# Kernel optimization log

Hardware: AMD Instinct MI355X
Metric: run time of the kernel (lower is better)

## Reference

```python
"""Hybrid streaming-encoder trunk: 4 interleaved residual layers.

Layer i uses token mixer (i mod 2):
  0 -> chunked spatial-gating MLP (gMLP SGU, 128-position causal blocks, 16 channel groups)
  1 -> RWKV-7 time mixing (token shift, data-dependent decay, generalized delta-rule state)
Every layer is followed by a gated ConvFFN channel mixer (causal depthwise conv, width 3).
Pre-RMSNorm before every sub-layer, plain residual adds, one final RMSNorm.

Input  x: (BATCH, SEQ, D_MODEL) float32
Output  : (BATCH, SEQ, D_MODEL)
"""
import jax, jax.numpy as jnp
from jax import lax

D_MODEL = 1024
BATCH = 8
SEQ = 4096
DEPTH = 4

CHUNK = 64
N_MIXERS = 2
N_A_LAYERS = (DEPTH + 1) // 2
N_B_LAYERS = DEPTH // 2

SGU_CHUNK = 2 * CHUNK
SGU_HALF = D_MODEL
SGU_GROUPS = 16
SGU_GROUP_DIM = SGU_HALF // SGU_GROUPS

RWKV_HEAD_DIM = 64
RWKV_HEADS = D_MODEL // RWKV_HEAD_DIM
DECAY_LORA = 64
AAA_LORA = 64
GATE_LORA = 160
GN_EPS = 64e-5
N_SHIFT_MIX = 6

FFN_DIM = 2816
CONV_WIDTH = 3
RMS_EPS = 1e-6


def rms_norm(x, g):
    xf = x.astype(jnp.float32)
    y = xf * lax.rsqrt(jnp.mean(xf * xf, axis=-1, keepdims=True) + RMS_EPS)
    return (y * g.astype(jnp.float32)).astype(x.dtype)


def sgu_mixer(h, w_in, b_in, g_v, w_s, b_s, w_out):
    """gMLP spatial gating: out = (u * (W_s v + b)) W_out, W_s lower-triangular per 128-block."""
    B, S, _ = h.shape
    z = jax.nn.gelu(h @ w_in + b_in, approximate=False)
    u, v = jnp.split(z, 2, axis=-1)
    v = rms_norm(v, g_v)
    n_blk = S // SGU_CHUNK
    v = v.reshape(B, n_blk, SGU_CHUNK, SGU_GROUPS, SGU_GROUP_DIM)
    causal = jnp.tril(jnp.ones((SGU_CHUNK, SGU_CHUNK), dtype=bool))
    w_causal = jnp.where(causal[None], w_s, 0)
    v = jnp.einsum('gts,bnsgc->bntgc', w_causal, v) + b_s.T[None, None, :, :, None]
    y = u * v.reshape(B, S, SGU_HALF)
    return y @ w_out


def token_shift(x):
    return jnp.pad(x, ((0, 0), (1, 0), (0, 0)))[:, :-1]


def wkv7_scan(r, w, k, v, a, b):
    """S_t = S_{t-1} diag(w_t) + (S_{t-1} a_t) b_t^T + v_t k_t^T ; y_t = S_t r_t.
    All inputs (B,S,H,N) float32; state (B,H,N_v,N_k)."""
    B, S, H, N = r.shape

    def step(state, inp):
        r_t, w_t, k_t, v_t, a_t, b_t = inp
        sa = jnp.einsum('bhvk,bhk->bhv', state, a_t)
        state = (state * w_t[:, :, None, :]
                 + sa[..., None] * b_t[:, :, None, :]
                 + v_t[..., None] * k_t[:, :, None, :])
        y_t = jnp.einsum('bhvk,bhk->bhv', state, r_t)
        return state, y_t

    xs = tuple(jnp.swapaxes(t, 0, 1) for t in (r, w, k, v, a, b))
    s0 = jnp.zeros((B, H, N, N), jnp.float32)
    _, ys = lax.scan(step, s0, xs)
    return jnp.swapaxes(ys, 0, 1)


def rwkv7_mixer(h, mu, w_r, w_k, w_v, w_o, w0, w1, w2, a0, a1, a2,
                g1, g2, k_k, k_a, r_k, ln_w, ln_b):
    B, S, D = h.shape
    H, N = RWKV_HEADS, RWKV_HEAD_DIM
    f32 = jnp.float32
    xx = token_shift(h) - h
    xr = h + xx * mu[0]
    xw = h + xx * mu[1]
    xk = h + xx * mu[2]
    xv = h + xx * mu[3]
    xa = h + xx * mu[4]
    xg = h + xx * mu[5]
    r = xr @ w_r
    k = xk @ w_k
    v = xv @ w_v
    w = -jax.nn.softplus(-(w0 + jnp.tanh(xw @ w1) @ w2)) - 0.5
    a = jax.nn.sigmoid(a0 + (xa @ a1) @ a2)
    g = jax.nn.sigmoid(xg @ g1) @ g2

    def heads(t):
        return t.reshape(B, S, H, N).astype(f32)

    kk = heads(k * k_k)
    kk = kk * lax.rsqrt(jnp.maximum(jnp.sum(kk * kk, -1, keepdims=True), 1e-24))
    k = k * (1 + (a - 1) * k_a)
    r_h, k_h, v_h, a_h = heads(r), heads(k), heads(v), heads(a)
    decay = jnp.exp(-jnp.exp(heads(w)))
    y = wkv7_scan(r_h, decay, k_h, v_h, -kk, kk * a_h)
    mean = jnp.mean(y, -1, keepdims=True)
    var = jnp.mean(jnp.square(y - mean), -1, keepdims=True)
    y = ((y - mean) * lax.rsqrt(var + GN_EPS)).reshape(B, S, D)
    y = y * ln_w.astype(f32) + ln_b.astype(f32)
    bonus = jnp.sum(r_h * k_h * r_k.astype(f32), -1, keepdims=True) * v_h
    y = (y + bonus.reshape(B, S, D)).astype(h.dtype)
    return (y * g) @ w_o


def conv_ffn(h, w_up, conv_w, conv_b, w_down):
    """Gated MLP with causal depthwise conv (width 3) between up-projection and activation."""
    S = h.shape[1]
    z = h @ w_up
    zp = jnp.pad(z, ((0, 0), (CONV_WIDTH - 1, 0), (0, 0)))
    z = sum(zp[:, j:j + S] * conv_w[j] for j in range(CONV_WIDTH)) + conv_b
    gate, val = jnp.split(z, 2, axis=-1)
    return (jax.nn.silu(gate) * val) @ w_down


def setup_inputs(seed: int = 0) -> dict:
    key = jax.random.key(seed)
    ks = iter(jax.random.split(key, 40))
    f32 = jnp.float32

    def nrm(shape, scale):
        return jax.random.normal(next(ks), shape, f32) * scale

    def gain(shape):
        return 1.0 + 0.05 * jax.random.normal(next(ks), shape, f32)

    D, NA, NB = D_MODEL, N_A_LAYERS, N_B_LAYERS
    H2, F2 = 2 * SGU_HALF, 2 * FFN_DIM
    return {
        "x": nrm((BATCH, SEQ, D), 1.0),
        "norm_mix_g": gain((DEPTH, D)),
        "norm_ffn_g": gain((DEPTH, D)),
        "norm_final_g": gain((D,)),
        "sgu_w_in": nrm((NA, D, H2), D ** -0.5),
        "sgu_b_in": nrm((NA, H2), 0.02),
        "sgu_g_v": gain((NA, SGU_HALF)),
        "sgu_w_s": nrm((NA, SGU_GROUPS, SGU_CHUNK, SGU_CHUNK), 0.5 * SGU_CHUNK ** -0.5),
        "sgu_b_s": gain((NA, SGU_GROUPS, SGU_CHUNK)),
        "sgu_w_out": nrm((NA, SGU_HALF, D), SGU_HALF ** -0.5),
        "rwkv_mu": jax.random.uniform(next(ks), (NB, N_SHIFT_MIX, D), f32),
        "rwkv_w_r": nrm((NB, D, D), D ** -0.5),
        "rwkv_w_k": nrm((NB, D, D), D ** -0.5),
        "rwkv_w_v": nrm((NB, D, D), D ** -0.5),
        "rwkv_w_o": nrm((NB, D, D), D ** -0.5),
        "rwkv_w0": jax.random.uniform(next(ks), (NB, D), f32, minval=-6.0, maxval=-1.0),
        "rwkv_w1": nrm((NB, D, DECAY_LORA), 0.1 * D ** -0.5),
        "rwkv_w2": nrm((NB, DECAY_LORA, D), 0.1 * DECAY_LORA ** -0.5),
        "rwkv_a0": nrm((NB, D), 0.1),
        "rwkv_a1": nrm((NB, D, AAA_LORA), 0.1 * D ** -0.5),
        "rwkv_a2": nrm((NB, AAA_LORA, D), 0.1 * AAA_LORA ** -0.5),
        "rwkv_g1": nrm((NB, D, GATE_LORA), D ** -0.5),
        "rwkv_g2": nrm((NB, GATE_LORA, D), GATE_LORA ** -0.5),
        "rwkv_k_k": 0.85 + 0.05 * jax.random.normal(next(ks), (NB, D), f32),
        "rwkv_k_a": gain((NB, D)),
        "rwkv_r_k": nrm((NB, RWKV_HEADS, RWKV_HEAD_DIM), 0.1),
        "rwkv_ln_w": gain((NB, D)),
        "rwkv_ln_b": nrm((NB, D), 0.02),
        "ffn_w_up": nrm((DEPTH, D, F2), D ** -0.5),
        "ffn_conv_w": nrm((DEPTH, CONV_WIDTH, F2), CONV_WIDTH ** -0.5),
        "ffn_conv_b": nrm((DEPTH, F2), 0.02),
        "ffn_w_down": nrm((DEPTH, FFN_DIM, D), FFN_DIM ** -0.5),
    }


def reference(x, norm_mix_g, norm_ffn_g, norm_final_g,
              sgu_w_in, sgu_b_in, sgu_g_v, sgu_w_s, sgu_b_s, sgu_w_out,
              rwkv_mu, rwkv_w_r, rwkv_w_k, rwkv_w_v, rwkv_w_o,
              rwkv_w0, rwkv_w1, rwkv_w2, rwkv_a0, rwkv_a1, rwkv_a2,
              rwkv_g1, rwkv_g2, rwkv_k_k, rwkv_k_a, rwkv_r_k, rwkv_ln_w, rwkv_ln_b,
              ffn_w_up, ffn_conv_w, ffn_conv_b, ffn_w_down):
    h = x
    for i in range(DEPTH):
        hn = rms_norm(h, norm_mix_g[i])
        j = i // N_MIXERS
        if i % N_MIXERS == 0:
            h = h + sgu_mixer(hn, sgu_w_in[j], sgu_b_in[j], sgu_g_v[j],
                              sgu_w_s[j], sgu_b_s[j], sgu_w_out[j])
        else:
            h = h + rwkv7_mixer(hn, rwkv_mu[j], rwkv_w_r[j], rwkv_w_k[j], rwkv_w_v[j], rwkv_w_o[j],
                                rwkv_w0[j], rwkv_w1[j], rwkv_w2[j],
                                rwkv_a0[j], rwkv_a1[j], rwkv_a2[j],
                                rwkv_g1[j], rwkv_g2[j], rwkv_k_k[j], rwkv_k_a[j], rwkv_r_k[j],
                                rwkv_ln_w[j], rwkv_ln_b[j])
        h = h + conv_ffn(rms_norm(h, norm_ffn_g[i]), ffn_w_up[i], ffn_conv_w[i],
                         ffn_conv_b[i], ffn_w_down[i])
    return rms_norm(h, norm_final_g)
```

## Files before the change

### kernel.hip

```cpp
#include <hip/hip_runtime.h>
#include <hip/hip_cooperative_groups.h>
#include <cstdio>
#include <cstdint>
#include <cmath>
namespace cg = cooperative_groups;
#ifndef MK_PROBE
#define MK_PROBE 0
#endif
#ifndef MK_PROBE_SEL
#define MK_PROBE_SEL 0
#endif
namespace pg8 {
#define PG8_LAS __attribute__((address_space(3)))
typedef unsigned short bf16_t;
typedef short bf16x8 __attribute__((ext_vector_type(8)));
typedef float f32x4 __attribute__((ext_vector_type(4)));
typedef float f32x2 __attribute__((ext_vector_type(2)));
typedef unsigned u32x4 __attribute__((ext_vector_type(4)));
typedef unsigned u32x2 __attribute__((ext_vector_type(2)));
constexpr int BM = 256, BK = 64, HALF = 128, HTB = HALF * BK * 2  , STAGE_BYTES = 8 * HTB, NXCD = 8, WGM = 8;

__host__ __device__ __forceinline__ int lds_byte(int r, int c) { const int st = (r >> 4) * 2 + (c >> 5), rr = r & 15, cc = c & 31, ob = rr * 64 + cc * 2; return st * 1024 + (ob ^ (((ob >> 9) & 1) << 5)); }
__host__ __device__ __forceinline__ void stage_rc(int b, int& R, int& C) { const int st = b / 1024, sb = b % 1024, swz = sb ^ (((sb >> 9) & 1) << 5); R = (st >> 1) * 16 + swz / 64; C = (st & 1) * 32 + (swz % 64) / 2; }
__host__ __device__ __forceinline__ int perm32(int rho) { const int n = rho >> 4, i = rho & 15; return 8 * (i >> 2) + 4 * n + (i & 3); }

struct Unit { int pm, pn; };
struct Gemm { const bf16_t* A; const bf16_t* Bt; int M, N, K, lda; };

struct StaticOrder {
    int nM, nN, nwg, G, c;
    __host__ __device__ void init(int nM_, int N, int G_, int c_) { nM = nM_; nN = N / BM; nwg = nM * nN; G = G_; c = c_; }
    __host__ __device__ bool next(int i, Unit& u) const {
        const long L = (long)i * G + c; if (L >= nwg) return false;
        int wgid = (int)L; { const int q = nwg / NXCD, r = nwg % NXCD, xcd = wgid % NXCD, off = wgid / NXCD; wgid = (xcd < r ? xcd * (q + 1) : r * (q + 1) + (xcd - r) * q) + off; }
        const int nig = WGM * nN, gid = wgid / nig, fm = gid * WGM, gsz = (nM - fm) < WGM ? (nM - fm) : WGM;
        u.pm = fm + ((wgid % nig) % gsz); u.pn = (wgid % nig) / gsz; return true;
    }
};

__device__ __forceinline__ unsigned cvt_pk_bf16(float lo, float hi) { unsigned r; asm volatile("v_cvt_pk_bf16_f32 %0, %1, %2" : "=v"(r) : "v"(lo), "v"(hi)); return r; }
__device__ __forceinline__ f32x2 gelu_pk(f32x2 v) {
    const f32x2 av = __builtin_elementwise_abs(v), d = av * 0.2316418882f + 1.0f;
    f32x2 t; t.x = __builtin_amdgcn_rcpf(d.x); t.y = __builtin_amdgcn_rcpf(d.y);
    f32x2 q = t * 0.5307027145f + (-0.7265760135f); q = q * t + 0.7107068705f; q = q * t + (-0.142248368f); q = q * t + 0.127414796f; q = q * t;
    const f32x2 s = (v * v) * (-0.72134752044f);
    f32x2 e; e.x = __builtin_amdgcn_exp2f(s.x); e.y = __builtin_amdgcn_exp2f(s.y);
    const f32x2 m = v * (q * e), r = v - m;
    f32x2 o; o.x = v.x < 0.f ? m.x : r.x; o.y = v.y < 0.f ? m.y : r.y; return o;
}

template <class Epi, class Sched, int AMAP, bool KDBL, bool ALIGN_EPI>
__device__ __forceinline__ void gemm_phase(PG8_LAS unsigned char* lds, const int tid, const Gemm g, const Sched& S, const Epi& E) {
    const int wid = __builtin_amdgcn_readfirstlane(tid >> 6), lane = tid & 63, wr = wid >> 2, wc = wid & 3, fr = lane & 15, fq = lane >> 4;
    const int K = g.K, nt = K / BK, lda = g.lda;
    unsigned voffA[2], voffB[2];
#pragma unroll
    for (int i = 0; i < 2; ++i) { int R, C; stage_rc(tid * 16 + i * 8192, R, C); const int Rb = Epi::PERM ? ((R & ~31) + perm32(R & 31)) : R;
        const int Ra = (AMAP == 2) ? (R - 2 * (R >> 6)) : R;
        voffA[i] = (unsigned)(Ra * lda + C) * 2u; voffB[i] = (unsigned)(Rb * K + C) * 2u; }
    const size_t kstep = (size_t)(BK * 2);
    const size_t hstepA = (size_t)((AMAP == 2) ? 124 : HALF) * lda * 2;
    const size_t hstepB = (size_t)HALF * K * 2;
    const size_t tstepB = 2 * hstepB;
    const size_t rowA = (size_t)lda * 2;
    const unsigned ldsw = (unsigned)wid * 1024u;
    const int aoff = lds_byte(wr * 64 + fr, fq * 8), boff = lds_byte(wc * 32 + fr, fq * 8);
#define PG8_ABASE(pm) ((const char*)g.A + (AMAP == 1 ? (size_t)(((pm) >> 4) * 4104 + 8 + ((pm) & 15) * 256) * rowA : (AMAP == 2 ? (size_t)(pm) * 248 * rowA : (size_t)(pm) * 256 * rowA)))
#define PG8_KA(base, t) (KDBL ? ((base) + (size_t)((t) & 15) * kstep - (size_t)((t) >> 4) * rowA) : ((base) + (size_t)(t) * kstep))
#define PG8_SA(b, h) (((b) * 2 + (h)) * HTB)
#define PG8_SB(b, h) ((4 + (b) * 2 + (h)) * HTB)
#define PG8_STAGE(bufoff, gbase, voff) do { _Pragma("unroll") for (int _i = 0; _i < 2; ++_i) \
        __builtin_amdgcn_global_load_lds((const unsigned*)((const char*)(gbase) + (voff)[_i]), (PG8_LAS unsigned*)(lds + (bufoff) + ldsw + _i * 8192), 16, 0, 0); } while (0)
#define PG8_LDA(dst, b, h) do { _Pragma("unroll") for (int m = 0; m < 4; ++m) _Pragma("unroll") for (int k = 0; k < 2; ++k) dst[m][k] = *(const PG8_LAS bf16x8*)(lds + PG8_SA(b, h) + aoff + m * 2048 + k * 1024); } while (0)
#define PG8_LDB(dst, b, h) do { _Pragma("unroll") for (int n = 0; n < 2; ++n) _Pragma("unroll") for (int k = 0; k < 2; ++k) dst[n][k] = *(const PG8_LAS bf16x8*)(lds + PG8_SB(b, h) + boff + n * 2048 + k * 1024); } while (0)
#define PG8_MMA(ai, bj, At, Bt) do { __builtin_amdgcn_s_setprio(1); _Pragma("unroll") for (int m = 0; m < 4; ++m) _Pragma("unroll") for (int n = 0; n < 2; ++n) _Pragma("unroll") for (int k = 0; k < 2; ++k) \
        acc[ai][bj][m][n] = __builtin_amdgcn_mfma_f32_16x16x32_bf16(Bt[n][k], At[m][k], acc[ai][bj][m][n], 0, 0, 0); __builtin_amdgcn_s_setprio(0); } while (0)
#define PG8_WAIT_V(n) asm volatile("s_waitcnt vmcnt(" #n ")" ::: "memory")
#define PG8_WAIT_L(n) asm volatile("s_waitcnt lgkmcnt(" #n ")" ::: "memory")
#define PG8_BAR __builtin_amdgcn_s_barrier()
#define PG8_SCHED __builtin_amdgcn_sched_barrier(0)
    Unit cur, nxt; int ui = 0;
    if (!S.next(0, cur)) return;
    f32x4 acc[2][2][4][2];
#pragma unroll
    for (int a = 0; a < 2; ++a)
#pragma unroll
        for (int b = 0; b < 2; ++b)
#pragma unroll
            for (int m = 0; m < 4; ++m)
#pragma unroll
                for (int n = 0; n < 2; ++n) acc[a][b][m][n] = (f32x4){0.f, 0.f, 0.f, 0.f};
    bf16x8 At[4][2], B0[2][2], B1[2][2];
    const char* cA = PG8_ABASE(cur.pm); const char* cB = (const char*)g.Bt + (size_t)cur.pn * tstepB;
    {
        const char* cA1 = PG8_KA(cA, 1);
        PG8_STAGE(PG8_SB(0, 0), cB, voffB); PG8_STAGE(PG8_SB(0, 1), cB + hstepB, voffB); PG8_STAGE(PG8_SA(0, 0), cA, voffA); PG8_STAGE(PG8_SA(0, 1), cA + hstepA, voffA);
        if (wr == 1) PG8_BAR;
        PG8_WAIT_V(2); PG8_BAR;
        PG8_STAGE(PG8_SB(1, 0), cB + kstep, voffB); PG8_STAGE(PG8_SA(1, 0), cA1, voffA); PG8_STAGE(PG8_SB(1, 1), cB + hstepB + kstep, voffB);
        PG8_WAIT_V(6); PG8_BAR;
    }
    for (;;) {
        const bool has_next = S.next(ui + 1, nxt);
        const char* nA = has_next ? PG8_ABASE(nxt.pm) : cA; const char* nB = has_next ? (const char*)g.Bt + (size_t)nxt.pn * tstepB : cB;
        for (int t = 0; t < nt; t += 2) {
            const bool last = (t == nt - 2);
            const char* a1 = PG8_KA(cA, t + 1);
            const char* a2 = last ? nA : PG8_KA(cA, t + 2); const char* b2 = last ? nB : cB + (size_t)(t + 2) * kstep;
            const char* a3 = last ? PG8_KA(nA, 1) : PG8_KA(cA, t + 3); const char* b3 = b2 + kstep;
            PG8_LDB(B0, 0, 0); PG8_LDB(B1, 0, 1); PG8_SCHED; PG8_LDA(At, 0, 0); PG8_STAGE(PG8_SA(1, 1), a1 + hstepA, voffA);
            PG8_WAIT_V(8); PG8_WAIT_L(0); PG8_BAR; PG8_MMA(0, 0, At, B0); PG8_MMA(0, 1, At, B1); PG8_BAR; PG8_SCHED;
            PG8_LDA(At, 0, 1); PG8_STAGE(PG8_SB(0, 0), b2, voffB); PG8_STAGE(PG8_SB(0, 1), b2 + hstepB, voffB); PG8_STAGE(PG8_SA(0, 0), a2, voffA);
            PG8_WAIT_V(8); PG8_WAIT_L(0); PG8_BAR; PG8_MMA(1, 0, At, B0); PG8_MMA(1, 1, At, B1); PG8_BAR; PG8_SCHED;
            PG8_LDB(B0, 1, 0); PG8_LDB(B1, 1, 1); PG8_SCHED; PG8_LDA(At, 1, 0); PG8_STAGE(PG8_SA(0, 1), a2 + hstepA, voffA);
            PG8_WAIT_V(8); PG8_WAIT_L(0); PG8_BAR; PG8_MMA(0, 0, At, B0); PG8_MMA(0, 1, At, B1); PG8_BAR; PG8_SCHED;
            PG8_LDA(At, 1, 1); PG8_STAGE(PG8_SB(1, 0), b3, voffB); PG8_STAGE(PG8_SB(1, 1), b3 + hstepB, voffB); PG8_STAGE(PG8_SA(1, 0), a3, voffA);
            PG8_WAIT_V(8); PG8_WAIT_L(0); PG8_BAR; PG8_MMA(1, 0, At, B0); PG8_MMA(1, 1, At, B1); PG8_BAR; PG8_SCHED;
        }
        if constexpr (ALIGN_EPI) { if (wr == 0) PG8_BAR; }
        E(acc, cur, wr, wc, fr, fq);
        if (!has_next) break;
#pragma unroll
        for (int a = 0; a < 2; ++a)
#pragma unroll
            for (int b = 0; b < 2; ++b)
#pragma unroll
                for (int m = 0; m < 4; ++m)
#pragma unroll
                    for (int n = 0; n < 2; ++n) acc[a][b][m][n] = (f32x4){0.f, 0.f, 0.f, 0.f};
        cur = nxt; cA = nA; cB = nB; ++ui;
        if constexpr (ALIGN_EPI) { if (wr == 1) PG8_BAR; }
    }
    PG8_WAIT_V(0);
    if constexpr (!ALIGN_EPI) { if (wr == 0) PG8_BAR; }
    PG8_BAR;
#undef PG8_ABASE
#undef PG8_KA
#undef PG8_SA
#undef PG8_SB
#undef PG8_STAGE
#undef PG8_LDA
#undef PG8_LDB
#undef PG8_MMA
#undef PG8_WAIT_V
#undef PG8_WAIT_L
#undef PG8_BAR
#undef PG8_SCHED
}
}
using pg8::bf16_t; using pg8::f32x4; using pg8::f32x2; using pg8::u32x4; using pg8::u32x2; using pg8::Unit; using pg8::cvt_pk_bf16;
#define LAS __attribute__((address_space(3)))
constexpr int BATCH = 8, SEQ = 4096, D = 1024, M = BATCH * SEQ, FF = 2816, FF2 = 5632;
constexpr int PADR = 8, SEQP = SEQ + PADR;
constexpr float RMS_EPS = 1e-6f, GN_EPS = 64e-5f;
constexpr size_t MiB = 1u << 20;
constexpr size_t WS_WSTAT = 2 * MiB;
constexpr size_t WJ_IN = 0, WJ_OUT = 4 * MiB, WJ_RKV = 6 * MiB, WJ_L2WA = 20 * MiB, WJ_L2G = 20 * MiB + 512 * 1024, WJ_O = 21 * MiB, WJ_STRIDE = 23 * MiB;
constexpr size_t WS_WFFN = 48 * MiB;
constexpr size_t WS_WDOWN = WS_WFFN + 11 * MiB;
constexpr size_t WS_A = 67 * MiB;
constexpr size_t WS_P = 134 * MiB;
constexpr size_t P_R = WS_P, P_K = WS_P + 64 * MiB, P_V = WS_P + 128 * MiB, P_LW = WS_P + 192 * MiB, P_LA = WS_P + 256 * MiB, P_WA = WS_P + 320 * MiB, P_GL = WS_P + 328 * MiB;
constexpr size_t P_U = WS_P, P_SV = WS_P + 64 * MiB;
constexpr size_t P_Z = WS_P, P_ACT = WS_P + 176 * MiB;
constexpr size_t WS_PA = WS_P + 352 * MiB, WS_PB = WS_PA + 2 * MiB, WS_PV = WS_PB + 2 * MiB;
constexpr size_t WS_END = WS_PV + 2 * MiB;

struct Args {
    const float* in[32]; float* out; unsigned char* ws; int ph_lo, ph_hi;
};
enum { I_X = 0, I_NMIX, I_NFFN, I_NFIN, I_SWIN, I_SBIN, I_SGV, I_SWS, I_SBS, I_SWOUT, I_MU, I_WR, I_WK, I_WV, I_WO, I_W0, I_W1, I_W2, I_A0, I_A1, I_A2, I_G1, I_G2, I_KK, I_KA, I_RK, I_LNW, I_LNB, I_FUP, I_FCW, I_FCB, I_FDN };

__device__ __forceinline__ float bf2f(unsigned short b) { return __uint_as_float((unsigned)b << 16); }
__device__ __forceinline__ float bflo(unsigned w) { return __uint_as_float(w << 16); }
__device__ __forceinline__ float bfhi(unsigned w) { return __uint_as_float(w & 0xffff0000u); }
__device__ __forceinline__ float wave_sum(float v) {
#pragma unroll
    for (int o = 1; o < 64; o <<= 1) v += __shfl_xor(v, o);
    return v;
}
__device__ __forceinline__ float row_rstd(const float* P, int row) { const f32x4* p = (const f32x4*)(P + (size_t)row * 16); const f32x4 a = p[0], b = p[1], c = p[2], d = p[3];
    const float s = ((a.x + a.y) + (a.z + a.w)) + ((b.x + b.y) + (b.z + b.w)) + ((c.x + c.y) + (c.z + c.w)) + ((d.x + d.y) + (d.z + d.w)); return rsqrtf(s * (1.f / D) + RMS_EPS); }
template <int CTRL> __device__ __forceinline__ float dpp_f(float v) { return __int_as_float(__builtin_amdgcn_mov_dpp(__float_as_int(v), CTRL, 0xf, 0xf, true)); }
__device__ __forceinline__ float sum8(float v) { v += dpp_f<0x141>(v); v += dpp_f<0xB1>(v); v += dpp_f<0x4E>(v); return v; }
__device__ __forceinline__ float sigmoidf_(float x) { return 1.f / (1.f + __expf(-x)); }

template <bool SCALE> struct EpiStore {
    static constexpr bool PERM = true;
    bf16_t* O; int ldc; int tsh; size_t split_stride; const float* ss;
    __device__ __forceinline__ void operator()(const f32x4 (&acc)[2][2][4][2], const Unit& u, int wr, int wc, int fr, int fq) const {
        bf16_t* base = O + (size_t)(u.pn >> tsh) * split_stride + (size_t)(u.pm * 256 + wr * 64 + fr) * ldc + (u.pn & ((1 << tsh) - 1)) * 256 + wc * 32 + 8 * fq;
        const int row0 = u.pm * 256 + wr * 64 + fr;
#pragma unroll
        for (int ai = 0; ai < 2; ++ai)
#pragma unroll
            for (int m = 0; m < 4; ++m) {
                const float rs = SCALE ? row_rstd(ss, row0 + ai * 128 + m * 16) : 1.f;
                bf16_t* rowp = base + (size_t)(ai * 128 + m * 16) * ldc;
#pragma unroll
                for (int bj = 0; bj < 2; ++bj) { const f32x4 v0 = acc[ai][bj][m][0] * rs, v1 = acc[ai][bj][m][1] * rs;
                    u32x4 w; w.x = cvt_pk_bf16(v0[0], v0[1]); w.y = cvt_pk_bf16(v0[2], v0[3]); w.z = cvt_pk_bf16(v1[0], v1[1]); w.w = cvt_pk_bf16(v1[2], v1[3]);
                    *(u32x4*)(rowp + bj * 128) = w; } }
    }
};
struct EpiSguIn {
    static constexpr bool PERM = true;
    bf16_t* U; bf16_t* V; const float* ss; const float* bias; float* ssv;
    __device__ __forceinline__ void operator()(const f32x4 (&acc)[2][2][4][2], const Unit& u, int wr, int wc, int fr, int fq) const {
        const bool isv = u.pn >= 4; bf16_t* base = isv ? V : U; const int colt = (u.pn & 3) * 256 + wc * 32 + 8 * fq, bcol = u.pn * 256 + wc * 32 + 8 * fq;
        f32x4 bv[2][2];
#pragma unroll
        for (int bj = 0; bj < 2; ++bj)
#pragma unroll
            for (int n = 0; n < 2; ++n) bv[bj][n] = *(const f32x4*)(bias + bcol + bj * 128 + 4 * n);
#pragma unroll
        for (int ai = 0; ai < 2; ++ai)
#pragma unroll
            for (int m = 0; m < 4; ++m) { const int row = u.pm * 256 + ai * 128 + wr * 64 + m * 16 + fr;
                const float rs = row_rstd(ss, row); float s = 0.f;
                bf16_t* rowp = base + (size_t)row * D + colt;
#pragma unroll
                for (int bj = 0; bj < 2; ++bj) { f32x4 v0 = acc[ai][bj][m][0] * rs + bv[bj][0], v1 = acc[ai][bj][m][1] * rs + bv[bj][1];
                    const f32x2 a = pg8::gelu_pk((f32x2){v0[0], v0[1]}), b = pg8::gelu_pk((f32x2){v0[2], v0[3]}), c = pg8::gelu_pk((f32x2){v1[0], v1[1]}), d = pg8::gelu_pk((f32x2){v1[2], v1[3]});
                    s += (a.x * a.x + a.y * a.y) + (b.x * b.x + b.y * b.y) + (c.x * c.x + c.y * c.y) + (d.x * d.x + d.y * d.y);
                    u32x4 w; w.x = cvt_pk_bf16(a.x, a.y); w.y = cvt_pk_bf16(b.x, b.y); w.z = cvt_pk_bf16(c.x, c.y); w.w = cvt_pk_bf16(d.x, d.y);
                    *(u32x4*)(rowp + bj * 128) = w; }
                if (isv) { s += __shfl_xor(s, 16); s += __shfl_xor(s, 32); if (fq == 0) ssv[(size_t)row * 16 + (u.pn - 4) * 4 + wc] = s; } }
    }
};
struct EpiResid {
    static constexpr bool PERM = true;
    float* h; bf16_t* hb; float* ssn;
    __device__ __forceinline__ void operator()(const f32x4 (&acc)[2][2][4][2], const Unit& u, int wr, int wc, int fr, int fq) const {
        const int colt = u.pn * 256 + wc * 32 + 8 * fq;
#pragma unroll
        for (int ai = 0; ai < 2; ++ai)
#pragma unroll
            for (int m = 0; m < 4; ++m) { const int row = u.pm * 256 + ai * 128 + wr * 64 + m * 16 + fr; float s = 0.f;
                float* hp = h + (size_t)row * D + colt; bf16_t* bp = hb + (size_t)row * D + colt;
#pragma unroll
                for (int bj = 0; bj < 2; ++bj) { const f32x4 v0 = *(const f32x4*)(hp + bj * 128) + acc[ai][bj][m][0], v1 = *(const f32x4*)(hp + bj * 128 + 4) + acc[ai][bj][m][1];
                    *(f32x4*)(hp + bj * 128) = v0; *(f32x4*)(hp + bj * 128 + 4) = v1;
                    s += (v0[0] * v0[0] + v0[1] * v0[1]) + (v0[2] * v0[2] + v0[3] * v0[3]) + (v1[0] * v1[0] + v1[1] * v1[1]) + (v1[2] * v1[2] + v1[3] * v1[3]);
                    u32x4 w; w.x = cvt_pk_bf16(v0[0], v0[1]); w.y = cvt_pk_bf16(v0[2], v0[3]); w.z = cvt_pk_bf16(v1[0], v1[1]); w.w = cvt_pk_bf16(v1[2], v1[3]);
                    *(u32x4*)(bp + bj * 128) = w; }
                s += __shfl_xor(s, 16); s += __shfl_xor(s, 32); if (fq == 0) ssn[(size_t)row * 16 + u.pn * 4 + wc] = s; }
    }
};
template <int CTRL> __device__ __forceinline__ f32x4 dpp4(f32x4 v) { f32x4 r; r.x = dpp_f<CTRL>(v.x); r.y = dpp_f<CTRL>(v.y); r.z = dpp_f<CTRL>(v.z); r.w = dpp_f<CTRL>(v.w); return r; }
struct EpiFfnUp {
    static constexpr bool PERM = true;
    bf16_t* ACT; const float* ss; const float* cw; const float* cb;
    __device__ __forceinline__ void conv4(f32x4& z0, f32x4& z1, f32x4& z2, f32x4& z3, const float (&rs)[4], const int (&tt)[4], const float* wcol, const float* bcol, int fr) const {
        const f32x4 w0 = *(const f32x4*)wcol, w1 = *(const f32x4*)(wcol + FF2), w2 = *(const f32x4*)(wcol + 2 * FF2), bb = *(const f32x4*)bcol;
#pragma unroll
        for (int e = 0; e < 4; ++e) {
            float cur = z3[e] * rs[3], c1 = dpp_f<0x121>(cur), c2 = dpp_f<0x122>(cur);
#define CONV_STEP(ZM, ZP, MI, HASP) { float prv = cur, p1 = c1, p2 = c2; if (HASP) { prv = ZP[e] * rs[MI - (HASP)]; p1 = dpp_f<0x121>(prv); p2 = dpp_f<0x122>(prv); } \
            float y1 = (fr == 0) ? p1 : c1, y2 = (fr < 2) ? p2 : c2; if (tt[MI] < 1) y1 = 0.f; if (tt[MI] < 2) y2 = 0.f; \
            ZM[e] = w0[e] * y2 + w1[e] * y1 + w2[e] * cur + bb[e]; cur = prv; c1 = p1; c2 = p2; }
            CONV_STEP(z3, z2, 3, 1) CONV_STEP(z2, z1, 2, 1) CONV_STEP(z1, z0, 1, 1) CONV_STEP(z0, z0, 0, 0)
#undef CONV_STEP
            asm volatile("" : "+v"(z0[e]), "+v"(z1[e]), "+v"(z2[e]), "+v"(z3[e]));
        }
    }
    __device__ __forceinline__ void operator()(f32x4 (&acc)[2][2][4][2], const Unit& u, int wr, int wc, int fr, int fq) const {
        const int f0 = u.pn * 128 + wc * 32 + 8 * fq;
#pragma unroll
        for (int ai = 0; ai < 2; ++ai) {
            const int gbase = u.pm * 248 - 2 + 62 * (2 * ai + wr) + fr;
            float rs[4]; int tt[4];
#pragma unroll
            for (int m = 0; m < 4; ++m) { const int g = gbase + 16 * m; const int gc = g < 0 ? 0 : (g >= M ? M - 1 : g); rs[m] = row_rstd(ss, gc); tt[m] = g & (SEQ - 1); asm volatile("" : "+v"(rs[m]) :: "memory"); }
#pragma unroll
            for (int n = 0; n < 2; ++n) {
                conv4(acc[ai][0][0][n], acc[ai][0][1][n], acc[ai][0][2][n], acc[ai][0][3][n], rs, tt, cw + f0 + 4 * n, cb + f0 + 4 * n, fr);
                asm volatile("" ::: "memory");
                conv4(acc[ai][1][0][n], acc[ai][1][1][n], acc[ai][1][2][n], acc[ai][1][3][n], rs, tt, cw + FF + f0 + 4 * n, cb + FF + f0 + 4 * n, fr);
                asm volatile("" ::: "memory");
#pragma unroll
                for (int m = 0; m < 4; ++m) { const int g = gbase + 16 * m;
                    if ((m > 0 || fr >= 2) && g < M) { const f32x4 gt = acc[ai][0][m][n], vl = acc[ai][1][m][n]; f32x4 o;
#pragma unroll
                        for (int e = 0; e < 4; ++e) o[e] = gt[e] * sigmoidf_(gt[e]) * vl[e];
                        u32x2 w; w.x = cvt_pk_bf16(o[0], o[1]); w.y = cvt_pk_bf16(o[2], o[3]);
                        *(u32x2*)(ACT + (size_t)g * FF + f0 + 4 * n) = w; } }
            }
        }
    }
};
struct EpiRkv {
    static constexpr bool PERM = true;
    bf16_t* R; bf16_t* WA; bf16_t* GL;
    __device__ __forceinline__ void operator()(const f32x4 (&acc)[2][2][4][2], const Unit& u, int wr, int wc, int fr, int fq) const {
        const int mode = u.pn < 12 ? 0 : (u.pn == 12 ? 1 : 2);
        bf16_t* base; int ldc, colt;
        if (mode == 0) { base = R + (size_t)(u.pn >> 2) * ((size_t)M * D); ldc = D; colt = (u.pn & 3) * 256 + wc * 32 + 8 * fq; }
        else if (mode == 1) { base = WA; ldc = 128; colt = wc * 32 + 8 * fq; }
        else { base = GL; ldc = 256; colt = wc * 32 + 8 * fq; }
#pragma unroll
        for (int ai = 0; ai < 2; ++ai)
#pragma unroll
            for (int m = 0; m < 4; ++m) { const int row = u.pm * 256 + ai * 128 + wr * 64 + m * 16 + fr;
                bf16_t* rowp = base + (size_t)row * ldc + colt;
#pragma unroll
                for (int bj = 0; bj < 2; ++bj) { f32x4 v0 = acc[ai][bj][m][0], v1 = acc[ai][bj][m][1];
                    if (mode == 1) { if (bj == 1) continue;
                        if (wc < 2) {
// ... 122 lines not shown
}

__device__ __forceinline__ void phase_ffn_conv(const Ctx& c, CA a, int layer, int half) {
    const bf16_t* Z = (const bf16_t*)(a->ws + P_Z); bf16_t* ACT = (bf16_t*)(a->ws + P_ACT) + (size_t)half * (M / 2) * FF;
    const float* cw = a->in[I_FCW] + (size_t)layer * 3 * FF2; const float* cb = a->in[I_FCB] + (size_t)layer * FF2;
    const int gt = c.bid * 512 + c.tid, NT = c.G * 512;
    for (int idx = gt; idx < (M / 2) * (FF / 8); idx += NT) {
        const int ml = idx / (FF / 8), f = (idx % (FF / 8)) * 8, t = ml & (SEQ - 1);
        float gsum[8], vsum[8];
#pragma unroll
        for (int e = 0; e < 8; ++e) { gsum[e] = cb[f + e]; vsum[e] = cb[FF + f + e]; }
#pragma unroll
        for (int jj = 0; jj < 3; ++jj) { const int dt = 2 - jj; if (t - dt < 0) continue;
            const u32x4 zg = *(const u32x4*)(Z + (size_t)(ml - dt) * FF2 + f), zv = *(const u32x4*)(Z + (size_t)(ml - dt) * FF2 + FF + f);
            const float* wg = cw + (size_t)jj * FF2 + f; const float* wv = wg + FF;
            const unsigned zgw[4] = {zg.x, zg.y, zg.z, zg.w}, zvw[4] = {zv.x, zv.y, zv.z, zv.w};
#pragma unroll
            for (int e = 0; e < 4; ++e) { gsum[2 * e] += wg[2 * e] * bflo(zgw[e]); gsum[2 * e + 1] += wg[2 * e + 1] * bfhi(zgw[e]); vsum[2 * e] += wv[2 * e] * bflo(zvw[e]); vsum[2 * e + 1] += wv[2 * e + 1] * bfhi(zvw[e]); } }
        float o[8];
#pragma unroll
        for (int e = 0; e < 8; ++e) o[e] = gsum[e] * sigmoidf_(gsum[e]) * vsum[e];
        u32x4 w; w.x = cvt_pk_bf16(o[0], o[1]); w.y = cvt_pk_bf16(o[2], o[3]); w.z = cvt_pk_bf16(o[4], o[5]); w.w = cvt_pk_bf16(o[6], o[7]);
        *(u32x4*)(ACT + (size_t)ml * FF + f) = w;
    }
}

__device__ __forceinline__ void phase_rwkv_prep(const Ctx& c, CA a, int layer) {
    const float* ss = (const float*)(a->ws + WS_PA); const float* g = a->in[I_NMIX] + (size_t)layer * D;
    bf16_t* hn = (bf16_t*)(a->ws + WS_A);
    const int gw = c.bid * 8 + c.wave, NGW = c.G * 8;
    f32x4 gg[4];
#pragma unroll
    for (int j = 0; j < 4; ++j) gg[j] = *((const f32x4*)g + c.lane + 64 * j);
    for (int m = gw; m < M; m += NGW) {
        const float rs = row_rstd(ss, m);
        const f32x4* hr = (const f32x4*)(a->out + (size_t)m * D) + c.lane; const int prow = (m >> 12) * SEQP + PADR + (m & (SEQ - 1));
        u32x2* br = (u32x2*)(hn + (size_t)prow * D) + c.lane;
#pragma unroll
        for (int j = 0; j < 4; ++j) { const f32x4 v = hr[64 * j] * rs * gg[j]; u32x2 w; w.x = cvt_pk_bf16(v.x, v.y); w.y = cvt_pk_bf16(v.z, v.w); br[64 * j] = w; }
    }
    for (int r = gw; r < BATCH * PADR; r += NGW) { const int prow = (r / PADR) * SEQP + (r % PADR); u32x2* br = (u32x2*)(hn + (size_t)prow * D) + c.lane;
#pragma unroll
        for (int j = 0; j < 4; ++j) br[64 * j] = (u32x2){0u, 0u}; }
}

__device__ __forceinline__ f32x4 bf4lo(u32x4 w) { return (f32x4){bflo(w.x), bfhi(w.x), bflo(w.y), bfhi(w.y)}; }
__device__ __forceinline__ f32x4 bf4hi(u32x4 w) { return (f32x4){bflo(w.z), bfhi(w.z), bflo(w.w), bfhi(w.w)}; }
__device__ __forceinline__ float hsum4(f32x4 p) { return (p.x + p.y) + (p.z + p.w); }
__device__ __forceinline__ void phase_scan(const Ctx& c, CA a, int j, int rp_unused) {
    LAS float* BIG = (LAS float*)c.lds; LAS float* VB = BIG + 2 * 5 * 2048; LAS float* YB = VB + 3 * 2048; LAS float* BON = YB + 2 * 2048;
    bf16_t* R = (bf16_t*)(a->ws + P_R); const bf16_t* Kb = (const bf16_t*)(a->ws + P_K); const bf16_t* Vb = (const bf16_t*)(a->ws + P_V);
    const bf16_t* LWb = (const bf16_t*)(a->ws + P_LW); const bf16_t* LAb = (const bf16_t*)(a->ws + P_LA); const bf16_t* Gb = (const bf16_t*)(a->ws + WS_A);
    const bool cons = c.tid < 256;
    constexpr int NCH = SEQ / 32;
    for (int unit = c.bid; unit < BATCH * 16; unit += c.G) {
        const int b = unit >> 4, hh = unit & 15;
        __syncthreads();
        if (cons) {
            const int rp = c.tid >> 3, q = c.tid & 7;
            f32x4 S00 = (f32x4){0.f, 0.f, 0.f, 0.f}, S01 = S00, S10 = S00, S11 = S00;
            __syncthreads();
            for (int i = 0; i <= NCH; ++i) {
                if (i < NCH) {
                    const LAS float* bg = BIG + (i & 1) * 5 * 2048 + 8 * q;
                    const LAS f32x4* pw = (const LAS f32x4*)bg; const LAS f32x4* pa = (const LAS f32x4*)(bg + 2048); const LAS f32x4* pb = (const LAS f32x4*)(bg + 2 * 2048);
                    const LAS f32x4* pk = (const LAS f32x4*)(bg + 3 * 2048); const LAS f32x4* pr = (const LAS f32x4*)(bg + 4 * 2048);
                    const LAS float* pv = VB + (i % 3) * 2048 + 2 * rp; LAS float* py = YB + (i & 1) * 2048 + 2 * rp;
                    f32x4 a0v = pa[0], a1v = pa[1], w0v = pw[0], w1v = pw[1], b0v = pb[0], b1v = pb[1], k0v = pk[0], k1v = pk[1], r0v = pr[0], r1v = pr[1];
                    f32x2 vv = *(const LAS f32x2*)pv;
#pragma unroll 2
                    for (int t = 0; t < 32; ++t) {
                        const int tn = (t + 1) & 31;
                        const f32x4 na0 = pa[tn * 16], na1 = pa[tn * 16 + 1], nw0 = pw[tn * 16], nw1 = pw[tn * 16 + 1], nb0 = pb[tn * 16], nb1 = pb[tn * 16 + 1],
                                    nk0 = pk[tn * 16], nk1 = pk[tn * 16 + 1], nr0 = pr[tn * 16], nr1 = pr[tn * 16 + 1];
                        const f32x2 nvv = *(const LAS f32x2*)(pv + tn * 64);
                        const float sa0 = sum8(hsum4(S00 * a0v + S01 * a1v)), sa1 = sum8(hsum4(S10 * a0v + S11 * a1v));
                        S00 = S00 * w0v + sa0 * b0v + vv.x * k0v; S01 = S01 * w1v + sa0 * b1v + vv.x * k1v;
                        S10 = S10 * w0v + sa1 * b0v + vv.y * k0v; S11 = S11 * w1v + sa1 * b1v + vv.y * k1v;
                        const float y0 = sum8(hsum4(S00 * r0v + S01 * r1v)), y1 = sum8(hsum4(S10 * r0v + S11 * r1v));
                        if (q == 0) *(LAS f32x2*)(py + t * 64) = (f32x2){y0, y1};
                        a0v = na0; a1v = na1; w0v = nw0; w1v = nw1; b0v = nb0; b1v = nb1; k0v = nk0; k1v = nk1; r0v = nr0; r1v = nr1; vv = nvv;
                    }
                }
                __syncthreads();
            }
        } else {
            const int pt = c.tid - 256, st = pt >> 3, sc = (pt & 7) * 8, ch = hh * 64 + sc;
            const float* pp = a->in[I_W0] + (size_t)j * D + ch; const f32x4 w0a = *(const f32x4*)pp, w0b = *(const f32x4*)(pp + 4);
            pp = a->in[I_A0] + (size_t)j * D + ch; const f32x4 a0a = *(const f32x4*)pp, a0b = *(const f32x4*)(pp + 4);
            pp = a->in[I_KK] + (size_t)j * D + ch; const f32x4 kka = *(const f32x4*)pp, kkb = *(const f32x4*)(pp + 4);
            pp = a->in[I_KA] + (size_t)j * D + ch; const f32x4 kaa = *(const f32x4*)pp, kab = *(const f32x4*)(pp + 4);
            pp = a->in[I_RK] + (size_t)j * D + ch; const f32x4 rka = *(const f32x4*)pp, rkb = *(const f32x4*)(pp + 4);
            pp = a->in[I_LNW] + (size_t)j * D + ch; const f32x4 lwa = *(const f32x4*)pp, lwb = *(const f32x4*)(pp + 4);
            pp = a->in[I_LNB] + (size_t)j * D + ch; const f32x4 lba = *(const f32x4*)pp, lbb = *(const f32x4*)(pp + 4);
            const size_t gbase = ((size_t)b * SEQ + st) * D + ch;
            u32x4 qr = *(const u32x4*)(R + gbase), qk = *(const u32x4*)(Kb + gbase), qv = *(const u32x4*)(Vb + gbase), qlw = *(const u32x4*)(LWb + gbase), qla = *(const u32x4*)(LAb + gbase), qg = qr;
#define SCAN_STAGE(n) { \
                f32x4 rr[2] = {bf4lo(qr), bf4hi(qr)}, kk_[2] = {bf4lo(qk), bf4hi(qk)}, vv_[2] = {bf4lo(qv), bf4hi(qv)}, lw_[2] = {bf4lo(qlw), bf4hi(qlw)}, la_[2] = {bf4lo(qla), bf4hi(qla)}; \
                const f32x4 w0_[2] = {w0a, w0b}, a0_[2] = {a0a, a0b}, kkp_[2] = {kka, kkb}, kap_[2] = {kaa, kab}, rkp_[2] = {rka, rkb}; \
                f32x4 dec[2], av[2], kn[2], kp[2]; float n2 = 0.f, bon = 0.f; \
                _Pragma("unroll") for (int h2 = 0; h2 < 2; ++h2) _Pragma("unroll") for (int e = 0; e < 4; ++e) { \
                    const float xw = -(w0_[h2][e] + lw_[h2][e]); const float sp = xw > 20.f ? xw : log1pf(expf(xw)); \
                    dec[h2][e] = expf(-expf(-sp - 0.5f)); av[h2][e] = 1.f / (1.f + expf(-(a0_[h2][e] + la_[h2][e]))); \
                    kn[h2][e] = kk_[h2][e] * kkp_[h2][e]; n2 += kn[h2][e] * kn[h2][e]; \
                    kp[h2][e] = kk_[h2][e] * (1.f + (av[h2][e] - 1.f) * kap_[h2][e]); bon += rr[h2][e] * kp[h2][e] * rkp_[h2][e]; } \
                n2 = sum8(n2); bon = sum8(bon); const float inv = rsqrtf(fmaxf(n2, 1e-24f)); \
                LAS float* bg = BIG + ((n) & 1) * 5 * 2048 + st * 64 + sc; \
                _Pragma("unroll") for (int h2 = 0; h2 < 2; ++h2) { const f32x4 kq = kn[h2] * inv; \
                    *(LAS f32x4*)(bg + 4 * h2) = dec[h2]; *(LAS f32x4*)(bg + 2048 + 4 * h2) = -kq; *(LAS f32x4*)(bg + 2 * 2048 + 4 * h2) = kq * av[h2]; \
                    *(LAS f32x4*)(bg + 3 * 2048 + 4 * h2) = kp[h2]; *(LAS f32x4*)(bg + 4 * 2048 + 4 * h2) = rr[h2]; \
                    *(LAS f32x4*)(VB + ((n) % 3) * 2048 + st * 64 + sc + 4 * h2) = vv_[h2]; } \
                if ((pt & 7) == 0) BON[((n) % 3) * 32 + st] = bon; }
#define SCAN_LOAD(n) { const size_t go = gbase + (size_t)(n) * 32 * D; qr = *(const u32x4*)(R + go); qk = *(const u32x4*)(Kb + go); qv = *(const u32x4*)(Vb + go); qlw = *(const u32x4*)(LWb + go); qla = *(const u32x4*)(LAb + go); }
            SCAN_STAGE(0)
            SCAN_LOAD(1)
            __syncthreads();
            for (int i = 0; i <= NCH; ++i) {
                u32x4 nr = qr, nk = qk, nv = qv, nlw = qlw, nla = qla, ng = qg;
                if (i + 2 < NCH) { const size_t go = gbase + (size_t)(i + 2) * 32 * D; nr = *(const u32x4*)(R + go); nk = *(const u32x4*)(Kb + go); nv = *(const u32x4*)(Vb + go); nlw = *(const u32x4*)(LWb + go); nla = *(const u32x4*)(LAb + go); }
                if (i < NCH) ng = *(const u32x4*)(Gb + gbase + (size_t)i * 32 * D);
                if (i >= 1) {
                    const int n = i - 1; const LAS float* yp = YB + (n & 1) * 2048 + st * 64 + sc; const LAS float* vp = VB + (n % 3) * 2048 + st * 64 + sc;
                    const f32x4 y0 = *(const LAS f32x4*)yp, y1 = *(const LAS f32x4*)(yp + 4), v0 = *(const LAS f32x4*)vp, v1 = *(const LAS f32x4*)(vp + 4); const float bon = BON[(n % 3) * 32 + st];
                    const float mean = sum8(hsum4(y0) + hsum4(y1)) * (1.f / 64.f); const f32x4 d0 = y0 - mean, d1 = y1 - mean;
                    const float rstd = rsqrtf(sum8(hsum4(d0 * d0) + hsum4(d1 * d1)) * (1.f / 64.f) + GN_EPS);
                    const f32x4 o0 = (d0 * rstd * lwa + lba + bon * v0) * bf4lo(qg), o1 = (d1 * rstd * lwb + lbb + bon * v1) * bf4hi(qg);
                    u32x4 w; w.x = cvt_pk_bf16(o0.x, o0.y); w.y = cvt_pk_bf16(o0.z, o0.w); w.z = cvt_pk_bf16(o1.x, o1.y); w.w = cvt_pk_bf16(o1.z, o1.w);
                    *(u32x4*)(R + gbase + (size_t)n * 32 * D) = w;
                }
                qg = ng;
                if (i + 1 < NCH) { SCAN_STAGE(i + 1) qr = nr; qk = nk; qv = nv; qlw = nlw; qla = nla; }
                __syncthreads();
            }
#undef SCAN_STAGE
#undef SCAN_LOAD
        }
    }
}

__device__ __forceinline__ void phase_final(const Ctx& c, CA a) {
    const float* ss = (const float*)(a->ws + WS_PA); const float* g = a->in[I_NFIN];
    const int gw = c.bid * 8 + c.wave, NGW = c.G * 8;
    f32x4 gg[4];
#pragma unroll
    for (int j = 0; j < 4; ++j) gg[j] = *((const f32x4*)g + c.lane + 64 * j);
    for (int m = gw; m < M; m += NGW) {
        const float rs = row_rstd(ss, m);
        f32x4* hr = (f32x4*)(a->out + (size_t)m * D) + c.lane;
#pragma unroll
        for (int j = 0; j < 4; ++j) hr[64 * j] = hr[64 * j] * rs * gg[j];
    }
}

constexpr int SLOTS = 11, NPH = 2 + 4 * SLOTS;
__host__ __device__ inline bool phase_active(int p) {
    if (p == 0 || p == NPH - 1) return true;
    const int i = (p - 1) / SLOTS, s = (p - 1) % SLOTS;
    if (s >= 5) return s == 6 || s == 10;
    return (i & 1) ? true : (s < 3);
}

__global__ void __launch_bounds__(512, 2) mk_fwd(Args a_) {
    extern __shared__ __attribute__((aligned(16))) unsigned char lds_raw[];
    int tid_ = threadIdx.x, bid_ = blockIdx.x, G_ = gridDim.x;
    CA a = (CA)__builtin_amdgcn_kernarg_segment_ptr();
    const int ph_lo = a_.ph_lo, ph_hi = a_.ph_hi;
    for (int p = ph_lo; p < ph_hi; ++p) {
        if (!phase_active(p)) continue;
        const int PL = (p - 1) / SLOTS, PS = (p - 1) % SLOTS; (void)PL; (void)PS;
        const int nrep = (MK_PROBE && p > 0 && p < NPH - 1 && (MK_PROBE_SEL)) ? 2 : 1;
        for (int rp = 0; rp < nrep; ++rp) {
        if (rp) cg::this_grid().sync();
        asm volatile("" : "+s"(a), "+s"(bid_), "+s"(G_)); asm volatile("" : "+v"(tid_));
        Ctx c; c.lds = (LAS unsigned char*)lds_raw; c.tid = tid_; c.lane = c.tid & 63; c.wave = __builtin_amdgcn_readfirstlane(c.tid >> 6); c.G = G_; c.bid = bid_;
        bf16_t* regA = (bf16_t*)(a->ws + WS_A);
        if (p == 0) phase_prologue(c, a);
        else if (p == NPH - 1) phase_final(c, a);
        else {
            const int layer = (p - 1) / SLOTS, s = (p - 1) % SLOTS, j = layer >> 1;
            unsigned char* wj = a->ws + WS_WSTAT + (size_t)j * WJ_STRIDE;
            float* ss_mix = (float*)(a->ws + WS_PA); float* ss_ffn = (float*)(a->ws + WS_PB); float* ss_next = ss_mix;
            if (s < 5 && !(layer & 1)) {
                if (s == 0) {
                    pg8::Gemm g{regA, (const bf16_t*)(wj + WJ_IN), M, 2048, D, D}; pg8::StaticOrder S; S.init(M / 256, 2048, c.G, c.bid);
                    EpiSguIn E{(bf16_t*)(a->ws + P_U), (bf16_t*)(a->ws + P_SV), ss_mix, a->in[I_SBIN] + (size_t)j * 2048, (float*)(a->ws + WS_PV)};
                    pg8::gemm_phase<EpiSguIn, pg8::StaticOrder, 0, false, true>(c.lds, c.tid, g, S, E);
                } else if (s == 1) { phase_ffn_weights(c, a, layer); phase_sgu_spatial(c, a, j, rp); }
                else {
                    pg8::Gemm g{(const bf16_t*)(a->ws + P_U), (const bf16_t*)(wj + WJ_OUT), M, D, D, D}; pg8::StaticOrder S; S.init(M / 256, D, c.G, c.bid);
                    EpiResid E{a->out, regA, ss_ffn};
                    pg8::gemm_phase<EpiResid, pg8::StaticOrder, 0, false, true>(c.lds, c.tid, g, S, E);
                }
            } else if (s < 5) {
                if (s == 0) phase_rwkv_prep(c, a, layer);
                else if (s == 1) {
                    pg8::Gemm g{regA, (const bf16_t*)(wj + WJ_RKV), M, 3584, 2048, D}; pg8::StaticOrder S; S.init(M / 256, 3584, c.G, c.bid);
                    EpiRkv E{(bf16_t*)(a->ws + P_R), (bf16_t*)(a->ws + P_WA), (bf16_t*)(a->ws + P_GL)};
                    pg8::gemm_phase<EpiRkv, pg8::StaticOrder, 1, true, true>(c.lds, c.tid, g, S, E);
                } else if (s == 2) {
                    { int kq = 128; asm volatile("" : "+s"(kq)); pg8::Gemm g{(const bf16_t*)(a->ws + P_WA), (const bf16_t*)(wj + WJ_L2WA), M, 2048, kq, kq}; pg8::StaticOrder S; S.init(M / 256, 2048, c.G, c.bid);
                      EpiStore<false> E{(bf16_t*)(a->ws + P_LW), D, 2, (size_t)M * D, nullptr};
                      pg8::gemm_phase<EpiStore<false>, pg8::StaticOrder, 0, false, true>(c.lds, c.tid, g, S, E); }
                    asm volatile("" : "+s"(a), "+s"(c.bid), "+s"(c.G), "+s"(wj)); asm volatile("" : "+v"(c.tid));
                    { int kq = 256; asm volatile("" : "+s"(kq)); pg8::Gemm g{(const bf16_t*)(a->ws + P_GL), (const bf16_t*)(wj + WJ_L2G), M, D, kq, kq}; pg8::StaticOrder S; S.init(M / 256, D, c.G, c.bid);
                      EpiStore<false> E{regA, D, 2, 0, nullptr};
                      pg8::gemm_phase<EpiStore<false>, pg8::StaticOrder, 0, false, true>(c.lds, c.tid, g, S, E); }
                } else if (s == 3) { if (c.bid >= 128) { Ctx c2 = c; c2.bid = c.bid - 128; c2.G = c.G - 128; phase_ffn_weights(c2, a, layer); } else phase_scan(c, a, j, rp); }
                else {
                    pg8::Gemm g{(const bf16_t*)(a->ws + P_R), (const bf16_t*)(wj + WJ_O), M, D, D, D}; pg8::StaticOrder S; S.init(M / 256, D, c.G, c.bid);
                    EpiResid E{a->out, regA, ss_ffn};
                    pg8::gemm_phase<EpiResid, pg8::StaticOrder, 0, false, true>(c.lds, c.tid, g, S, E);
                }
            }
            else if (s == 6) {
                pg8::Gemm g{regA - 2 * D, (const bf16_t*)(a->ws + WS_WFFN), M, FF2, D, D}; pg8::StaticOrder S; S.init(133, FF2, c.G, c.bid);
                EpiFfnUp E{(bf16_t*)(a->ws + P_ACT), ss_ffn, a->in[I_FCW] + (size_t)layer * 3 * FF2, a->in[I_FCB] + (size_t)layer * FF2};
                pg8::gemm_phase<EpiFfnUp, pg8::StaticOrder, 2, false, true>(c.lds, c.tid, g, S, E);
            }
            else {
                pg8::Gemm g{(const bf16_t*)(a->ws + P_ACT), (const bf16_t*)(a->ws + WS_WDOWN), M, D, FF, FF}; pg8::StaticOrder S; S.init(M / 256, D, c.G, c.bid);
                EpiResid E{a->out, regA, ss_next};
                pg8::gemm_phase<EpiResid, pg8::StaticOrder, 0, false, true>(c.lds, c.tid, g, S, E);
            }
        }
        }
        if (p + 1 < ph_hi) cg::this_grid().sync();
    }
}

constexpr int LDS_BYTES = 147456;
#ifndef MK_ONE_LAUNCH
#define MK_ONE_LAUNCH 1
#endif
extern "C" void kernel_launch(void* const* d_in, const int* in_sizes, int n_in, void* d_out, int out_size, void* d_ws, size_t ws_size, hipStream_t stream) {
    static int grid = 0;
    if (grid == 0) {
        if (n_in != 32 || out_size != M * D || ws_size < WS_END) { fprintf(stderr, "kernel_launch: unexpected shapes (n_in %d out %d ws %zu, need %zu)\n", n_in, out_size, ws_size, (size_t)WS_END); grid = -1; return; }
        int dev = 0, cus = 0, per_cu = 0;
        (void)hipGetDevice(&dev); (void)hipDeviceGetAttribute(&cus, hipDeviceAttributeMultiprocessorCount, dev);
        if (hipFuncSetAttribute((const void*)mk_fwd, hipFuncAttributeMaxDynamicSharedMemorySize, LDS_BYTES) != hipSuccess) { fprintf(stderr, "kernel_launch: hipFuncSetAttribute failed\n"); grid = -1; return; }
        (void)hipOccupancyMaxActiveBlocksPerMultiprocessor(&per_cu, (const void*)mk_fwd, 512, LDS_BYTES);
        if (per_cu < 1) per_cu = 1;
        grid = cus * 1;
        (void)hipGetLastError();
    }
    if (grid < 0) return;
    Args a{};
    for (int i = 0; i < 32; ++i) a.in[i] = (const float*)d_in[i];
    a.out = (float*)d_out; a.ws = (unsigned char*)d_ws;
#if MK_ONE_LAUNCH
    a.ph_lo = 0; a.ph_hi = NPH;
    void* args[] = {&a};
    hipError_t e = hipLaunchCooperativeKernel((const void*)mk_fwd, dim3(grid), dim3(512), args, LDS_BYTES, stream);
    if (e != hipSuccess) fprintf(stderr, "cooperative launch failed: %s (grid %d)\n", hipGetErrorString(e), grid);
#else
    for (int p = 0; p < NPH; ++p) { if (!phase_active(p)) continue; a.ph_lo = p; a.ph_hi = p + 1; hipLaunchKernelGGL(mk_fwd, dim3(grid), dim3(512), LDS_BYTES, stream, a); }
#endif
}
```

Before: 7.581 ms.

## Replace cooperative grid sync with hierarchical per-XCD atomic barrier

Swaps cg::this_grid().sync() between phases (after the first) for a custom two-level barrier. Blocks first gather on a per-XCD counter, then one block per XCD arrives at a top-level counter, which is meant to reduce cross-die atomic contention and barrier latency. A control region in the workspace is zeroed with a memset before each launch. The barrier adds timeout and spin-cap logic, relies on the hardware XCC id register, and its correctness depends on the release/acquire fences.

```diff
diff --git a/kernel.hip b/kernel.hip
--- a/kernel.hip
+++ b/kernel.hip
@@ -154,6 +154,7 @@
 constexpr int PADR = 8, SEQP = SEQ + PADR;
 constexpr float RMS_EPS = 1e-6f, GN_EPS = 64e-5f;
 constexpr size_t MiB = 1u << 20;
+constexpr size_t WS_CTL = 0, CTL_BYTES = 16384;
 constexpr size_t WS_WSTAT = 2 * MiB;
 constexpr size_t WJ_IN = 0, WJ_OUT = 4 * MiB, WJ_RKV = 6 * MiB, WJ_L2WA = 20 * MiB, WJ_L2G = 20 * MiB + 512 * 1024, WJ_O = 21 * MiB, WJ_STRIDE = 23 * MiB;
 constexpr size_t WS_WFFN = 48 * MiB;
@@ -582,6 +583,74 @@
     }
 }
 
+#define XB_TMO      128
+#define XB_XCNT(j)  (256  + 64 * (j))
+#define XB_XSUB(j)  (1280 + 64 * (j))
+#define XB_XGEN(j)  (2304 + 64 * (j))
+#define XB_TOP      3328
+#define XB_TOPGEN   3392
+#define XCD_BAR_WORDS 3456
+#define XB_SPIN_CAP (1u << 18)
+
+__device__ __forceinline__ unsigned xb_ld(unsigned* p)              { return __hip_atomic_load(p, __ATOMIC_RELAXED, __HIP_MEMORY_SCOPE_AGENT); }
+__device__ __forceinline__ unsigned xb_add(unsigned* p, unsigned v) { return __hip_atomic_fetch_add(p, v, __ATOMIC_RELAXED, __HIP_MEMORY_SCOPE_AGENT); }
+__device__ __forceinline__ unsigned xb_xcc_id() { return (unsigned)__builtin_amdgcn_s_getreg((3 << 11) | 20) & 0xFu; }
+#define XB_SPIN(cond, bar) do { unsigned _sp = 0; while (cond) { __builtin_amdgcn_s_sleep(1); \
+    if ((++_sp & 255u) == 0u) { if (xb_ld(&(bar)[XB_TMO])) break; if (_sp > XB_SPIN_CAP) { atomicAdd(&(bar)[XB_TMO], 1u); break; } } } } while (0)
+
+struct XcdBarrier {
+    unsigned* bar; unsigned x;
+    volatile LAS unsigned* st;
+};
+
+__device__ __forceinline__ XcdBarrier xcd_barrier_post(unsigned* bar, volatile LAS unsigned* st) {
+    XcdBarrier b; b.bar = bar; b.x = xb_xcc_id(); b.st = st;
+    if (threadIdx.x == 0) (void)xb_add(&bar[XB_XCNT(b.x)], 1u);
+    return b;
+}
+__device__ __forceinline__ void xcd_barrier_complete(unsigned* bar, unsigned x, unsigned& nloc, unsigned& nx) {
+    const unsigned G = gridDim.x * gridDim.y * gridDim.z;
+    unsigned sum, cnt, mine, sp = 0u;
+    for (;;) {
+        sum = 0u; cnt = 0u; mine = 0u;
+#pragma unroll
+        for (unsigned j = 0; j < 16; ++j) { const unsigned c = xb_ld(&bar[XB_XCNT(j)]); sum += c; cnt += (c > 0u) ? 1u : 0u; mine = (j == x) ? c : mine; }
+        if (sum == G) break;
+        __builtin_amdgcn_s_sleep(1);
+        if ((++sp & 255u) == 0u) { if (xb_ld(&bar[XB_TMO])) break; if (sp > XB_SPIN_CAP) { atomicAdd(&bar[XB_TMO], 1u); break; } }
+    }
+    nloc = mine > 0u ? mine : 1u; nx = cnt > 0u ? cnt : 1u;
+}
+
+__device__ __forceinline__ void xcd_barrier(const XcdBarrier& b) {
+    asm volatile("s_waitcnt vmcnt(0)" ::: "memory");
+    __syncthreads();
+    if (threadIdx.x == 0) {
+        unsigned* bar = b.bar;
+        __builtin_amdgcn_s_waitcnt(0);
+        unsigned nloc = b.st[0], nx = b.st[1];
+        if (nloc == 0u) { xcd_barrier_complete(bar, b.x, nloc, nx); b.st[0] = nloc; b.st[1] = nx; }
+        const unsigned old = xb_add(&bar[XB_XSUB(b.x)], 1u);
+        const unsigned gen = old / nloc;
+        if (old + 1u == (gen + 1u) * nloc) {
+            __builtin_amdgcn_fence(__ATOMIC_RELEASE, "agent");
+            asm volatile("s_waitcnt vmcnt(0)" ::: "memory");
+            const unsigned og = xb_add(&bar[XB_TOP], 1u);
+            const unsigned tg = og / nx;
+            if (og + 1u == (tg + 1u) * nx) xb_add(&bar[XB_TOPGEN], 1u);
+            else XB_SPIN(xb_ld(&bar[XB_TOPGEN]) == tg, bar);
+            __builtin_amdgcn_fence(__ATOMIC_ACQUIRE, "agent");
+            xb_add(&bar[XB_XGEN(b.x)], 1u);
+            asm volatile("s_waitcnt vmcnt(0)" ::: "memory");
+        } else {
+            XB_SPIN(xb_ld(&bar[XB_XGEN(b.x)]) == gen, bar);
+            __builtin_amdgcn_fence(__ATOMIC_ACQUIRE, "agent");
+            asm volatile("s_waitcnt vmcnt(0)" ::: "memory");
+        }
+    }
+    __syncthreads();
+}
+
 constexpr int SLOTS = 11, NPH = 2 + 4 * SLOTS;
 __host__ __device__ inline bool phase_active(int p) {
     if (p == 0 || p == NPH - 1) return true;
@@ -593,6 +662,10 @@
 __global__ void __launch_bounds__(512, 2) mk_fwd(Args a_) {
     extern __shared__ __attribute__((aligned(16))) unsigned char lds_raw[];
     int tid_ = threadIdx.x, bid_ = blockIdx.x, G_ = gridDim.x;
+    volatile LAS unsigned* xst = (volatile LAS unsigned*)((LAS unsigned char*)lds_raw + 131072 + 64);
+    if (tid_ < 2) xst[tid_] = 0u;
+    __syncthreads();
+    const XcdBarrier xbar = xcd_barrier_post((unsigned*)(a_.ws + WS_CTL), xst);
     CA a = (CA)__builtin_amdgcn_kernarg_segment_ptr();
     const int ph_lo = a_.ph_lo, ph_hi = a_.ph_hi;
     for (int p = ph_lo; p < ph_hi; ++p) {
@@ -654,7 +727,7 @@
             }
         }
         }
-        if (p + 1 < ph_hi) cg::this_grid().sync();
+        if (p + 1 < ph_hi) { if (p == 0) cg::this_grid().sync(); else xcd_barrier(xbar); }
     }
 }
 
@@ -675,6 +748,7 @@
         (void)hipGetLastError();
     }
     if (grid < 0) return;
+    if (hipMemsetAsync((char*)d_ws + WS_CTL, 0, CTL_BYTES, stream) != hipSuccess) { fprintf(stderr, "kernel_launch: memset failed\n"); return; }
     Args a{};
     for (int i = 0; i < 32; ++i) a.in[i] = (const float*)d_in[i];
     a.out = (float*)d_out; a.ws = (unsigned char*)d_ws;
```

Result: faster. 7.314 ms (-3.5%).
